# Optimization experiments

Hardware: AMD Instinct MI355X
Metric: run time of the kernel (lower is better)

Reference implementation:

```python
import jax, jax.numpy as jnp
from jax import lax
import numpy as np

D_MODEL = 1024
BATCH = 32
SEQ = 2048
DEPTH = 2
DEC_BATCH = 4
DEC_SEQ = 4096

GRID_W = 64
ATTN_HEADS = 8
ATTN_HEAD_DIM = 64
ATTN_WIDTH = ATTN_HEADS * ATTN_HEAD_DIM
WIN_ROWS = 8
WIN_COLS = 16
QBLK_COLS = 16
KBLK_COLS = QBLK_COLS + WIN_COLS
N_CBLK = GRID_W // QBLK_COLS
SSM_HEADS = 8
SSM_HEAD_DIM = 64
SSM_WIDTH = SSM_HEADS * SSM_HEAD_DIM
SSM_GROUPS = 2
SSM_STATE = 128
CONV_W = 5
CONV_DIM = SSM_WIDTH + 2 * SSM_GROUPS * SSM_STATE
CHUNK = 128
D_MIX = ATTN_WIDTH + SSM_WIDTH
D_IN_PROJ = 3 * ATTN_WIDTH + SSM_WIDTH + CONV_DIM + 2 * SSM_HEADS
SPLITS = [ATTN_WIDTH, 2 * ATTN_WIDTH, 3 * ATTN_WIDTH, 3 * ATTN_WIDTH + SSM_WIDTH,
          3 * ATTN_WIDTH + SSM_WIDTH + CONV_DIM]
D_FF = 2816
ALPHA = (2 * DEPTH) ** 0.25
BETA = (8 * DEPTH) ** -0.25
LN_EPS = 1e-5
RMS_EPS = 1e-6


def layer_norm(x, g, b):
    x32 = x.astype(jnp.float32)
    mu = jnp.mean(x32, axis=-1, keepdims=True)
    xc = x32 - mu
    var = jnp.mean(xc * xc, axis=-1, keepdims=True)
    y = xc * lax.rsqrt(var + LN_EPS) * g.astype(jnp.float32) + b.astype(jnp.float32)
    return y.astype(x.dtype)


def rms_norm(x, g):
    x32 = x.astype(jnp.float32)
    y = x32 * lax.rsqrt(jnp.mean(x32 * x32, axis=-1, keepdims=True) + RMS_EPS)
    return y * g.astype(jnp.float32)


def swiglu_ffn(x, w_gate, w_up, w_down):
    return (jax.nn.silu(x @ w_gate) * (x @ w_up)) @ w_down


def neighbourhood_attention(q, k, v, rpb):
    bsz, t, h, dh = q.shape
    rows = t // GRID_W
    kr = min(WIN_ROWS, rows)
    qcol = np.arange(GRID_W).reshape(N_CBLK, QBLK_COLS)
    kstart = np.clip(np.arange(N_CBLK) * QBLK_COLS - WIN_COLS // 2, 0, GRID_W - KBLK_COLS)
    kcol = kstart[:, None] + np.arange(KBLK_COLS)
    cstart = np.clip(qcol - WIN_COLS // 2, 0, GRID_W - WIN_COLS)
    col_valid = (kcol[:, None, :] >= cstart[:, :, None]) & (kcol[:, None, :] < cstart[:, :, None] + WIN_COLS)
    col_off = np.clip(kcol[:, None, :] - qcol[:, :, None] + WIN_COLS - 1, 0, 2 * WIN_COLS - 2)
    rpb_cols = jnp.where(col_valid, rpb[:, :, col_off].astype(jnp.float32), -jnp.inf)

    qg = q.reshape(bsz, rows, N_CBLK, QBLK_COLS, h, dh)
    kg_cols = k.reshape(bsz, rows, GRID_W, h, dh)[:, :, kcol]
    vg_cols = v.reshape(bsz, rows, GRID_W, h, dh)[:, :, kcol]

    def row_block(r):
        rs = jnp.clip(r - kr // 2, 0, rows - kr)
        k_blk = lax.dynamic_slice_in_dim(kg_cols, rs, kr, axis=1)
        v_blk = lax.dynamic_slice_in_dim(vg_cols, rs, kr, axis=1)
        q_blk = lax.dynamic_index_in_dim(qg, r, axis=1, keepdims=False)
        row_off = rs + jnp.arange(kr) - r + (WIN_ROWS - 1)
        bias = jnp.take(rpb_cols, row_off, axis=1).transpose(0, 2, 3, 1, 4)
        s = jnp.einsum('bjqhd,brjkhd->bhjqrk', q_blk, k_blk).astype(jnp.float32) + bias[None]
        p = jax.nn.softmax(s.reshape(s.shape[:4] + (kr * KBLK_COLS,)), axis=-1).reshape(s.shape)
        o = jnp.einsum('bhjqrk,brjkhd->bjqhd', p.astype(v.dtype), v_blk)
        return o.reshape(bsz, GRID_W, h, dh)

    out = lax.map(row_block, jnp.arange(rows))
    return jnp.moveaxis(out, 0, 1).reshape(bsz, t, h * dh)


def ssd_chunked(x, dt, a, b_mat, c_mat):
    bsz, t, h, p = x.shape
    g, n = b_mat.shape[2], b_mat.shape[3]
    e = h // g
    nc = t // CHUNK
    xd = (x.astype(jnp.float32) * dt[..., None]).reshape(bsz, nc, CHUNK, g, e, p)
    la = (dt * a).reshape(bsz, nc, CHUNK, g, e).transpose(0, 3, 4, 1, 2)
    a_cum = jnp.cumsum(la, axis=-1)
    bc = b_mat.astype(jnp.float32).reshape(bsz, nc, CHUNK, g, n)
    cc = c_mat.astype(jnp.float32).reshape(bsz, nc, CHUNK, g, n)
    cb = jnp.einsum('bclgn,bcsgn->bgcls', cc, bc)
    seg = a_cum[..., :, None] - a_cum[..., None, :]
    causal = np.tril(np.ones((CHUNK, CHUNK), dtype=bool))
    decay = jnp.exp(jnp.where(causal, seg, -jnp.inf))
    y_diag = jnp.einsum('bgcls,bgecls,bcsgep->bclgep', cb, decay, xd)
    decay_states = jnp.exp(a_cum[..., -1:] - a_cum)
    states = jnp.einsum('bclgn,bgecl,bclgep->bcgepn', bc, decay_states, xd)
    chunk_decay = jnp.exp(a_cum[..., -1])

    def step(hstate, inp):
        st, dec = inp
        return hstate * dec[..., None, None] + st, hstate

    _, prev = lax.scan(step, jnp.zeros_like(states[:, 0]),
                       (jnp.moveaxis(states, 1, 0), jnp.moveaxis(chunk_decay, 3, 0)))
    prev = jnp.moveaxis(prev, 0, 1)
    y_off = jnp.einsum('bclgn,bcgepn,bgecl->bclgep', cc, prev, jnp.exp(a_cum))
    return (y_diag + y_off).reshape(bsz, t, h, p)


def dwconv_centred(u, w, b):
    c = u.shape[-1]
    out = lax.conv_general_dilated(u, w[:, None, :].astype(u.dtype), window_strides=(1,),
                                   padding=[(CONV_W // 2, CONV_W // 2)],
                                   dimension_numbers=('NWC', 'WIO', 'NWC'), feature_group_count=c)
    return out + b


def ssd_mixer(z, xbc, dt_raw, conv_w, conv_b, dt_bias, a_log, d_skip, norm_g):
    bsz, t = z.shape[:2]
    xbc = jax.nn.silu(dwconv_centred(xbc, conv_w, conv_b))
    xs = xbc[..., :SSM_WIDTH].reshape(bsz, t, SSM_HEADS, SSM_HEAD_DIM)
    bm = xbc[..., SSM_WIDTH:SSM_WIDTH + SSM_GROUPS * SSM_STATE].reshape(bsz, t, SSM_GROUPS, SSM_STATE)
    cm = xbc[..., SSM_WIDTH + SSM_GROUPS * SSM_STATE:].reshape(bsz, t, SSM_GROUPS, SSM_STATE)
    dt = jax.nn.softplus(dt_raw.astype(jnp.float32).reshape(bsz, t, 2, SSM_HEADS) + dt_bias.astype(jnp.float32))
    a = -jnp.exp(a_log.astype(jnp.float32))
    y_f = ssd_chunked(xs, dt[:, :, 0], a[0], bm, cm)
    y_b = ssd_chunked(xs[:, ::-1], dt[:, ::-1, 1], a[1], bm[:, ::-1], cm[:, ::-1])[:, ::-1]
    y = y_f + y_b + d_skip.astype(jnp.float32)[:, None] * xs.astype(jnp.float32)
    y = y.reshape(bsz, t, SSM_WIDTH)
    return rms_norm(y * jax.nn.silu(z.astype(jnp.float32)), norm_g).astype(z.dtype)


def hybrid_mixer(x, w_in, conv_w, conv_b, dt_bias, a_log, d_skip, ssm_norm_g, attn_norm_g, rpb, w_out):
    bsz, t, _ = x.shape
    proj = x @ w_in
    q, k, v, z, xbc, dt_raw = jnp.split(proj, SPLITS, axis=-1)
    q = q.reshape(bsz, t, ATTN_HEADS, ATTN_HEAD_DIM) * (ATTN_HEAD_DIM ** -0.5)
    k = k.reshape(bsz, t, ATTN_HEADS, ATTN_HEAD_DIM)
    v = v.reshape(bsz, t, ATTN_HEADS, ATTN_HEAD_DIM)
    attn = rms_norm(neighbourhood_attention(q, k, v, rpb), attn_norm_g).astype(x.dtype)
    ssm = ssd_mixer(z, xbc, dt_raw, conv_w, conv_b, dt_bias, a_log, d_skip, ssm_norm_g)
    return jnp.concatenate([attn, ssm], axis=-1) @ w_out


def setup_inputs(seed: int = 0) -> dict:
    key = jax.random.key(seed)
    ks = jax.random.split(key, 26)
    nrm = lambda k, shape, s: jax.random.normal(k, shape, jnp.float32) * s
    dt0 = jnp.exp(jax.random.uniform(ks[10], (DEPTH, 2, SSM_HEADS), jnp.float32,
                                     minval=float(np.log(1e-3)), maxval=float(np.log(1e-1))))
    return {
        "x_prompt": nrm(ks[0], (BATCH, SEQ, D_MODEL), 1.0),
        "x_sample": nrm(ks[1], (DEC_BATCH, DEC_SEQ, D_MODEL), 1.0),
        "ffn1_w_gate": nrm(ks[2], (DEPTH, D_MODEL, D_FF), D_MODEL ** -0.5),
        "ffn1_w_up": nrm(ks[3], (DEPTH, D_MODEL, D_FF), D_MODEL ** -0.5),
        "ffn1_w_down": nrm(ks[4], (DEPTH, D_FF, D_MODEL), BETA * D_FF ** -0.5),
        "ln1_g": 1.0 + nrm(ks[5], (DEPTH, D_MODEL), 0.02),
        "ln1_b": nrm(ks[6], (DEPTH, D_MODEL), 0.02),
        "w_in": nrm(ks[7], (DEPTH, D_MODEL, D_IN_PROJ), D_MODEL ** -0.5),
        "conv_w": nrm(ks[8], (DEPTH, CONV_W, CONV_DIM), CONV_W ** -0.5),
        "conv_b": nrm(ks[9], (DEPTH, CONV_DIM), 0.01),
        "dt_bias": dt0 + jnp.log(-jnp.expm1(-dt0)),
        "a_log": jnp.log(jax.random.uniform(ks[11], (DEPTH, 2, SSM_HEADS), jnp.float32, minval=1.0, maxval=16.0)),
        "d_skip": 1.0 + nrm(ks[12], (DEPTH, SSM_HEADS), 0.02),
        "ssm_norm_g": 1.0 + nrm(ks[13], (DEPTH, SSM_WIDTH), 0.02),
        "attn_norm_g": 1.0 + nrm(ks[14], (DEPTH, ATTN_WIDTH), 0.02),
        "rpb": nrm(ks[15], (DEPTH, ATTN_HEADS, 2 * WIN_ROWS - 1, 2 * WIN_COLS - 1), 0.1),
        "w_out": nrm(ks[16], (DEPTH, D_MIX, D_MODEL), BETA * D_MIX ** -0.5),
        "ln2_g": 1.0 + nrm(ks[17], (DEPTH, D_MODEL), 0.02),
        "ln2_b": nrm(ks[18], (DEPTH, D_MODEL), 0.02),
        "ffn2_w_gate": nrm(ks[19], (DEPTH, D_MODEL, D_FF), D_MODEL ** -0.5),
        "ffn2_w_up": nrm(ks[20], (DEPTH, D_MODEL, D_FF), D_MODEL ** -0.5),
        "ffn2_w_down": nrm(ks[21], (DEPTH, D_FF, D_MODEL), BETA * D_FF ** -0.5),
        "ln3_g": 1.0 + nrm(ks[22], (DEPTH, D_MODEL), 0.02),
        "ln3_b": nrm(ks[23], (DEPTH, D_MODEL), 0.02),
    }


def reference(x_prompt, x_sample, ffn1_w_gate, ffn1_w_up, ffn1_w_down, ln1_g, ln1_b, w_in, conv_w, conv_b,
              dt_bias, a_log, d_skip, ssm_norm_g, attn_norm_g, rpb, w_out, ln2_g, ln2_b,
              ffn2_w_gate, ffn2_w_up, ffn2_w_down, ln3_g, ln3_b):
    def trunk(x):
        for l in range(DEPTH):
            x = layer_norm(ALPHA * x + 0.5 * swiglu_ffn(x, ffn1_w_gate[l], ffn1_w_up[l], ffn1_w_down[l]),
                           ln1_g[l], ln1_b[l])
            mix = hybrid_mixer(x, w_in[l], conv_w[l], conv_b[l], dt_bias[l], a_log[l], d_skip[l],
                               ssm_norm_g[l], attn_norm_g[l], rpb[l], w_out[l])
            x = layer_norm(ALPHA * x + mix, ln2_g[l], ln2_b[l])
            x = layer_norm(ALPHA * x + 0.5 * swiglu_ffn(x, ffn2_w_gate[l], ffn2_w_up[l], ffn2_w_down[l]),
                           ln3_g[l], ln3_b[l])
        return x

    y_prompt = trunk(x_prompt)
    y_sample = trunk(x_sample)
    return (y_prompt, y_sample)
```

## Files before the change

### kernel.hip

```cpp
#include <hip/hip_runtime.h>
#include <hip/hip_cooperative_groups.h>
#include <cstdio>
#include <cstdint>
namespace cg = cooperative_groups;
namespace pg8 {
#define PG8_LAS __attribute__((address_space(3)))
typedef unsigned short bf16_t;
typedef short bf16x8 __attribute__((ext_vector_type(8)));
typedef float f32x4 __attribute__((ext_vector_type(4)));
typedef unsigned u32x4 __attribute__((ext_vector_type(4)));
constexpr int BM = 256, BK = 64, HALF = 128, HTB = HALF * BK * 2  , STAGE_BYTES = 8 * HTB, NXCD = 8, WGM = 8;

__host__ __device__ __forceinline__ int lds_byte(int r, int c) { const int st = (r >> 4) * 2 + (c >> 5), rr = r & 15, cc = c & 31, ob = rr * 64 + cc * 2; return st * 1024 + (ob ^ (((ob >> 9) & 1) << 5)); }
__host__ __device__ __forceinline__ void stage_rc(int b, int& R, int& C) { const int st = b / 1024, sb = b % 1024, swz = sb ^ (((sb >> 9) & 1) << 5); R = (st >> 1) * 16 + swz / 64; C = (st & 1) * 32 + (swz % 64) / 2; }
__host__ __device__ __forceinline__ int perm32(int rho) { const int n = rho >> 4, i = rho & 15; return 8 * (i >> 2) + 4 * n + (i & 3); }

struct Unit { int pm, pn; };
struct Gemm { const bf16_t* A; const bf16_t* Bt; int M, N, K; };

struct StaticOrder {
    int nM, nN, nwg, G, c;
    __host__ __device__ void init(int M, int N, int G_, int c_) { nM = M / BM; nN = N / BM; nwg = nM * nN; G = G_; c = c_; }
    __host__ __device__ bool next(int i, Unit& u) const {
        const long L = (long)i * G + c; if (L >= nwg) return false;
// ... 407 lines not shown
        __syncthreads();
        for (int i = 0; i < 32; ++i) {
            const int ti = dir == 0 ? i : 31 - i;
            const float d = Lw[10272 + ti], dtv = Lw[10240 + ti], xv = Lw[8192 + ti * 64 + p], xdt = xv * dtv;
            float y = 0.f;
#pragma unroll
            for (int k4 = 0; k4 < 8; ++k4) { const f32x4 bv = *(const LAS f32x4*)(Lw + ti * 128 + 32 * nq + 4 * k4), cv = *(const LAS f32x4*)(Lw + 4096 + ti * 128 + 32 * nq + 4 * k4);
#pragma unroll
                for (int e = 0; e < 4; ++e) { s[4 * k4 + e] = s[4 * k4 + e] * d + xdt * bv[e]; y += s[4 * k4 + e] * cv[e]; } }
            y += __shfl_xor(y, 16); y += __shfl_xor(y, 32);
            if (nq == 0) atomicAdd(Y + (size_t)(s0 + tbase + ti) * 512 + h * 64 + p, y + (dir == 0 ? dskip * xv : 0.f));
        }
    }
}

__device__ __forceinline__ void attn_naive_unit(int m, int wave, int lane, const bf16* QKV, const float* rpb, const float* gattn, bf16* MIX, LAS float* Ps, volatile LAS float* exch, int parity) {
    const int h = wave; int s0, T; seq_of_row(m, s0, T);
    const int tl = m - s0, r = tl >> 6, qc = tl & 63, rows = T >> 6;
    const int cstart = min(max(qc - 8, 0), 48), rs = min(max(r - 4, 0), rows - 8);
    float q[64];
    { const bf16* qp = QKV + (size_t)m * 1536 + h * 64;
#pragma unroll
      for (int i = 0; i < 8; ++i) { const u32x4 v = *(const u32x4*)(qp + 8 * i); q[8 * i] = bf_lo(v.x); q[8 * i + 1] = bf_hi(v.x); q[8 * i + 2] = bf_lo(v.y); q[8 * i + 3] = bf_hi(v.y);
          q[8 * i + 4] = bf_lo(v.z); q[8 * i + 5] = bf_hi(v.z); q[8 * i + 6] = bf_lo(v.w); q[8 * i + 7] = bf_hi(v.w); } }
    float sc[2];
#pragma unroll
    for (int k2 = 0; k2 < 2; ++k2) { const int kk = lane + 64 * k2, kri = kk >> 4, kci = kk & 15; const int kt = s0 + (rs + kri) * 64 + cstart + kci;
        const bf16* kp = QKV + (size_t)kt * 1536 + 512 + h * 64; float d = 0.f;
#pragma unroll
        for (int i = 0; i < 8; ++i) { const u32x4 v = *(const u32x4*)(kp + 8 * i);
            d += q[8 * i] * bf_lo(v.x) + q[8 * i + 1] * bf_hi(v.x) + q[8 * i + 2] * bf_lo(v.y) + q[8 * i + 3] * bf_hi(v.y) + q[8 * i + 4] * bf_lo(v.z) + q[8 * i + 5] * bf_hi(v.z) + q[8 * i + 6] * bf_lo(v.w) + q[8 * i + 7] * bf_hi(v.w); }
        sc[k2] = d + rpb[h * 465 + (rs + kri - r + 7) * 31 + (cstart + kci - qc + 15)]; }
    const float mx = wave_max(fmaxf(sc[0], sc[1]));
    const float p0 = __expf(sc[0] - mx), p1 = __expf(sc[1] - mx);
    const float inv = 1.f / wave_sum(p0 + p1);
    Ps[lane] = p0 * inv; Ps[lane + 64] = p1 * inv;
    LDS_WAIT(); asm volatile("" ::: "memory");
    float o = 0.f; const bf16* vbase = QKV + 1024 + h * 64 + lane;
#pragma unroll 4
    for (int kk = 0; kk < 128; kk += 4) { const f32x4 pv = *(const LAS f32x4*)(Ps + kk); const int kt = s0 + (rs + (kk >> 4)) * 64 + cstart + (kk & 15);
#pragma unroll
        for (int e = 0; e < 4; ++e) o += pv[e] * bf2f(vbase[(size_t)(kt + e) * 1536]); }
    const float ssq = wave_sum(o * o);
    if (lane == 0) exch[parity * 8 + h] = ssq;
    __syncthreads();
    float tot = 0.f;
#pragma unroll
    for (int i = 0; i < 8; ++i) tot += exch[parity * 8 + i];
    const float scl = 1.f / sqrtf(tot * (1.f / 512.f) + RMS_EPS);
    MIX[(size_t)m * 1024 + h * 64 + lane] = f2bf(o * scl * gattn[h * 64 + lane]);
}


typedef short bf16x8v __attribute__((ext_vector_type(8)));
typedef short s16x4v __attribute__((ext_vector_type(4)));
#define MFMA16(a, b, c) __builtin_amdgcn_mfma_f32_16x16x32_bf16((a), (b), (c), 0, 0, 0)
constexpr int VPITCH = 144, VHEAD = 512 * VPITCH;
__device__ __forceinline__ void attn_fast_unit(int u, const bf16* QKV, const float* TB  , const float* gattn, bf16* MIX, float* SSQA, LAS unsigned char* lds, int tid, int wave, int lane) {
    const int hp = u / 1280, gr = u % 1280;
    int s0, rows, r;
    if (gr < 1024) { s0 = (gr >> 5) * 2048; r = gr & 31; rows = 32; } else { const int g2 = gr - 1024; s0 = MPROMPT + (g2 >> 6) * 4096; r = g2 & 63; rows = 64; }
    const int rs = min(max(r - 4, 0), rows - 8);
    __syncthreads();
    { u32x4 v[16];
#pragma unroll
      for (int i = 0; i < 16; ++i) { const int id = i * 512 + tid, c = id & 7, key = (id >> 3) & 511, hh = id >> 12;
          v[i] = *(const u32x4*)(QKV + (size_t)(s0 + rs * 64 + key) * 1536 + 1024 + (2 * hp + hh) * 64 + 8 * c); }
#pragma unroll
      for (int i = 0; i < 16; ++i) { const int id = i * 512 + tid, c = id & 7, key = (id >> 3) & 511, hh = id >> 12;
          *(LAS u32x4*)(lds + hh * VHEAD + key * VPITCH + 16 * c) = v[i]; } }
    __syncthreads();
    const int hh = wave >> 2, j = wave & 3, h = 2 * hp + hh, fr = lane & 15, fq = lane >> 4;
    const int kstart = j == 0 ? 0 : (j == 1 ? 8 : (j == 2 ? 24 : 32));
    const int qtok = s0 + r * 64 + 16 * j + fr;
    const bf16x8v q0 = *(const bf16x8v*)(QKV + (size_t)qtok * 1536 + h * 64 + 8 * fq), q1 = *(const bf16x8v*)(QKV + (size_t)qtok * 1536 + h * 64 + 32 + 8 * fq);
    f32x4 sacc[16];
    const float* tb = TB + (size_t)((h * 4 + j) * 15 + (rs - r + 7)) * 512 + fr * 32 + 4 * fq;
#pragma unroll
    for (int kt = 0; kt < 16; ++kt) { const int kri = kt >> 1; const size_t ktok = (size_t)(s0 + (rs + kri) * 64 + kstart + 16 * (kt & 1) + fr);
        const bf16x8v k0 = *(const bf16x8v*)(QKV + ktok * 1536 + 512 + h * 64 + 8 * fq), k1 = *(const bf16x8v*)(QKV + ktok * 1536 + 512 + h * 64 + 32 + 8 * fq);
        f32x4 a = {0.f, 0.f, 0.f, 0.f}; a = MFMA16(k0, q0, a); a = MFMA16(k1, q1, a);
        sacc[kt] = a + *(const f32x4*)(tb + kri * 512 + 16 * (kt & 1)); }
    float mx = -INFINITY;
#pragma unroll
    for (int kt = 0; kt < 16; ++kt) mx = fmaxf(mx, fmaxf(fmaxf(sacc[kt][0], sacc[kt][1]), fmaxf(sacc[kt][2], sacc[kt][3])));
    mx = fmaxf(mx, __shfl_xor(mx, 16)); mx = fmaxf(mx, __shfl_xor(mx, 32));
    float l = 0.f;
#pragma unroll
    for (int kt = 0; kt < 16; ++kt) {
#pragma unroll
        for (int i = 0; i < 4; ++i) { const float pz = __builtin_amdgcn_exp2f(sacc[kt][i] - mx); sacc[kt][i] = pz; l += pz; } }
    l += __shfl_xor(l, 16); l += __shfl_xor(l, 32);
    f32x4 o[4];
#pragma unroll
    for (int dt = 0; dt < 4; ++dt) o[dt] = (f32x4){0.f, 0.f, 0.f, 0.f};
    const LAS unsigned char* vb = lds + hh * VHEAD + (kstart + 4 * fq + ((lane & 15) >> 2)) * VPITCH + 8 * (lane & 3);
#pragma unroll
    for (int ks = 0; ks < 8; ++ks) {
        u32x4 pw; pw.x = pkbf(sacc[2 * ks][0], sacc[2 * ks][1]); pw.y = pkbf(sacc[2 * ks][2], sacc[2 * ks][3]); pw.z = pkbf(sacc[2 * ks + 1][0], sacc[2 * ks + 1][1]); pw.w = pkbf(sacc[2 * ks + 1][2], sacc[2 * ks + 1][3]);
        const bf16x8v pf = __builtin_bit_cast(bf16x8v, pw);
#pragma unroll
        for (int dt = 0; dt < 4; ++dt) {
            const s16x4v lo = __builtin_amdgcn_ds_read_tr16_b64_v4i16((LAS s16x4v*)(vb + ks * 64 * VPITCH + 32 * dt));
            const s16x4v hi = __builtin_amdgcn_ds_read_tr16_b64_v4i16((LAS s16x4v*)(vb + (ks * 64 + 16) * VPITCH + 32 * dt));
            const bf16x8v vf = __builtin_shufflevector(lo, hi, 0, 1, 2, 3, 4, 5, 6, 7);
            o[dt] = MFMA16(vf, pf, o[dt]); } }
    const float inv = 1.f / l; float ssq = 0.f;
#pragma unroll
    for (int dt = 0; dt < 4; ++dt) { o[dt] = o[dt] * inv; ssq += (o[dt][0] * o[dt][0] + o[dt][1] * o[dt][1]) + (o[dt][2] * o[dt][2] + o[dt][3] * o[dt][3]); }
    ssq += __shfl_xor(ssq, 16); ssq += __shfl_xor(ssq, 32);
    if (fq == 0) atomicAdd(SSQA + qtok, ssq);
#pragma unroll
    for (int dt = 0; dt < 4; ++dt) { const f32x4 gv = *(const f32x4*)(gattn + h * 64 + 16 * dt + 4 * fq); const f32x4 ov = o[dt] * gv;
        u32x2 w; w.x = pkbf(ov[0], ov[1]); w.y = pkbf(ov[2], ov[3]); *(u32x2*)(MIX + (size_t)qtok * 1024 + h * 64 + 16 * dt + 4 * fq) = w; }
}

typedef float f32x16 __attribute__((ext_vector_type(16)));
#define MFMA32(a, b, c) __builtin_amdgcn_mfma_f32_32x32x16_bf16((a), (b), (c), 0, 0, 0)
constexpr float LOG2E = 1.4426950408889634f;
constexpr int TPITCH = 272;
__device__ __forceinline__ void conv_item(int it, const bf16* RAW, const float* DTraw, const float* cw, const float* cb, const float* dt_bias, const float* a_log,
                                          bf16* XT, bf16* BT, bf16* BTOK, bf16* CTOK, float* CUM, float* DTA, float* WST, LAS unsigned char* lds, int tid, int wave, int lane) {
    const int ck = it >> 3, sl = it & 7, m0 = ck * 128; int s0, T; seq_of_row(m0, s0, T); const int tl0 = m0 - s0;
    const int cg = tid & 15, tg = tid >> 4, c0 = 128 * sl + 8 * cg;
    float x[8][8];
#pragma unroll
    for (int i = 0; i < 8; ++i) { const int tt = tl0 + 4 * tg - 2 + i; u32x4 v = {0u, 0u, 0u, 0u};
        if (tt >= 0 && tt < T) v = *(const u32x4*)(RAW + (size_t)(s0 + tt) * 1024 + c0);
        x[i][0] = bf_lo(v.x); x[i][1] = bf_hi(v.x); x[i][2] = bf_lo(v.y); x[i][3] = bf_hi(v.y); x[i][4] = bf_lo(v.z); x[i][5] = bf_hi(v.z); x[i][6] = bf_lo(v.w); x[i][7] = bf_hi(v.w); }
    float o[4][8];
    { const f32x4 b0 = *(const f32x4*)(cb + c0), b1 = *(const f32x4*)(cb + c0 + 4);
#pragma unroll
      for (int tk = 0; tk < 4; ++tk) { o[tk][0] = b0[0]; o[tk][1] = b0[1]; o[tk][2] = b0[2]; o[tk][3] = b0[3]; o[tk][4] = b1[0]; o[tk][5] = b1[1]; o[tk][6] = b1[2]; o[tk][7] = b1[3]; }
#pragma unroll
      for (int j = 0; j < 5; ++j) { const f32x4 w0 = *(const f32x4*)(cw + j * 1024 + c0), w1 = *(const f32x4*)(cw + j * 1024 + c0 + 4);
#pragma unroll
          for (int tk = 0; tk < 4; ++tk) { o[tk][0] += x[tk + j][0] * w0[0]; o[tk][1] += x[tk + j][1] * w0[1]; o[tk][2] += x[tk + j][2] * w0[2]; o[tk][3] += x[tk + j][3] * w0[3];
              o[tk][4] += x[tk + j][4] * w1[0]; o[tk][5] += x[tk + j][5] * w1[1]; o[tk][6] += x[tk + j][6] * w1[2]; o[tk][7] += x[tk + j][7] * w1[3]; } }
#pragma unroll
      for (int tk = 0; tk < 4; ++tk)
#pragma unroll
          for (int e = 0; e < 8; ++e) o[tk][e] = silu_f(o[tk][e]); }
    __syncthreads();
    if (sl >= 4) { bf16* dst = (sl < 6 ? BTOK : CTOK) + (size_t)(m0 + 4 * tg) * 256 + 128 * (sl & 1) + 8 * cg;
#pragma unroll
        for (int tk = 0; tk < 4; ++tk) { u32x4 w; w.x = pkbf(o[tk][0], o[tk][1]); w.y = pkbf(o[tk][2], o[tk][3]); w.z = pkbf(o[tk][4], o[tk][5]); w.w = pkbf(o[tk][6], o[tk][7]); *(u32x4*)(dst + (size_t)tk * 256) = w; } }
    if (sl < 6) {
#pragma unroll
        for (int e = 0; e < 8; ++e) { u32x2 w; w.x = pkbf(o[0][e], o[1][e]); w.y = pkbf(o[2][e], o[3][e]); *(LAS u32x2*)(lds + (8 * cg + e) * TPITCH + 8 * tg) = w; }
        __syncthreads();
        bf16* dbase = sl < 4 ? XT + ((size_t)ck * 16 + 4 * sl) * 4096 : BT + ((size_t)ck * 8 + 4 * (sl - 4)) * 4096;
#pragma unroll
        for (int i = 0; i < 4; ++i) { const int r_ = tid & 31, pc = (tid >> 5) & 15;
            *(u32x4*)(dbase + (size_t)i * 4096 + (pc * 32 + r_) * 8) = *(const LAS u32x4*)(lds + (32 * i + r_) * TPITCH + 16 * pc); }
    }
    if (sl == 0) {
#pragma unroll
        for (int q = 0; q < 2; ++q) { const int sr = 2 * wave + q, dir = sr >> 3;
            const float a = -expf(a_log[sr]) * LOG2E, bias = dt_bias[sr];
            const float dt0 = softplus_f(DTraw[(size_t)(m0 + 2 * lane) * 16 + sr] + bias), dt1 = softplus_f(DTraw[(size_t)(m0 + 2 * lane + 1) * 16 + sr] + bias);
            const float v0 = dt0 * a, v1 = dt1 * a; float inc = v0 + v1;
#pragma unroll
            for (int ofs = 1; ofs < 64; ofs <<= 1) { const float t = __shfl_up(inc, ofs); if (lane >= ofs) inc += t; }
            const float excl = inc - (v0 + v1), total = __shfl(inc, 63);
            float c0_, c1_;
            if (dir == 0) { c0_ = excl + v0; c1_ = inc; } else { c0_ = total - excl; c1_ = total - excl - v0; }
            const float tot = total;
            const size_t off = ((size_t)ck * 16 + sr) * 128 + 2 * lane;
            *(pg8::f32x2e*)(CUM + off) = (pg8::f32x2e){c0_, c1_}; *(pg8::f32x2e*)(DTA + off) = (pg8::f32x2e){dt0, dt1};
            ((unsigned*)WST)[off >> 1] = pkbf(__builtin_amdgcn_exp2f(tot - c0_) * dt0, __builtin_amdgcn_exp2f(tot - c1_) * dt1); }
    }
}
struct S12Ops { bf16x8v bf[8]; u32x4 xr[8]; u32x4 w[8]; };
__device__ __forceinline__ void s12_load(S12Ops& o, int ck, int g, int h, int sr, int pt, int nt, int r, int hh, const bf16* XT, const bf16* BT, const bf16* WSTb) {
    const bf16* bp = BT + ((size_t)ck * 8 + 4 * g + nt) * 4096 + (hh * 32 + r) * 8;
    const bf16* xp = XT + ((size_t)ck * 16 + 2 * h + pt) * 4096 + (hh * 32 + r) * 8;
    const bf16* wp = WSTb + ((size_t)ck * 16 + sr) * 128 + 8 * hh;
#pragma unroll
    for (int kk = 0; kk < 8; ++kk) { o.bf[kk] = *(const bf16x8v*)(bp + kk * 512); o.xr[kk] = *(const u32x4*)(xp + kk * 512); o.w[kk] = *(const u32x4*)(wp + 16 * kk); }
}
__device__ __forceinline__ void s12_unit(int u, const bf16* XT, const bf16* BT, const float* CUM, const bf16* WSTb, bf16* PREV, int wave, int lane) {
    int b, h, dir, c0, nc;
    if (u < 64) { b = u >> 4; h = (u & 15) >> 1; dir = u & 1; c0 = 512 + b * 32; nc = 32; } else { const int v = u - 64; b = v >> 4; h = (v & 15) >> 1; dir = v & 1; c0 = b * 16; nc = 16; }
    const int g = h >> 2, sr = dir * 8 + h, pt = wave >> 2, nt = wave & 3, r = lane & 31, hh = lane >> 5;
    f32x16 prev;
#pragma unroll
    for (int i = 0; i < 16; ++i) prev[i] = 0.f;
    S12Ops cur; s12_load(cur, dir == 0 ? c0 : c0 + nc - 1, g, h, sr, pt, nt, r, hh, XT, BT, WSTb);
    for (int ci = 0; ci < nc; ++ci) { const int ck = dir == 0 ? c0 + ci : c0 + nc - 1 - ci;
        S12Ops nxt; { const int cin = ci + 1 < nc ? ci + 1 : ci; s12_load(nxt, dir == 0 ? c0 + cin : c0 + nc - 1 - cin, g, h, sr, pt, nt, r, hh, XT, BT, WSTb); }
        const float cd = __builtin_amdgcn_exp2f(CUM[((size_t)ck * 16 + sr) * 128 + (dir == 0 ? 127 : 0)]);
        bf16* pp = PREV + (((size_t)ck * 8 + h) * 2 + dir) * 8192 + pt * 4096 + r * 8 + 4 * hh;
#pragma unroll
        for (int q = 0; q < 4; ++q) { u32x2 w; w.x = pkbf(prev[4 * q], prev[4 * q + 1]); w.y = pkbf(prev[4 * q + 2], prev[4 * q + 3]);
            *(u32x2*)(pp + ((2 * nt + (q >> 1)) * 2 + (q & 1)) * 256) = w; }
        f32x16 st;
#pragma unroll
        for (int i = 0; i < 16; ++i) st[i] = 0.f;
#pragma unroll
        for (int kk = 0; kk < 8; ++kk) { const u32x4 xr = cur.xr[kk], wv = cur.w[kk];
            u32x4 xw; xw.x = pkbf(bf_lo(xr.x) * bf_lo(wv.x), bf_hi(xr.x) * bf_hi(wv.x)); xw.y = pkbf(bf_lo(xr.y) * bf_lo(wv.y), bf_hi(xr.y) * bf_hi(wv.y));
            xw.z = pkbf(bf_lo(xr.z) * bf_lo(wv.z), bf_hi(xr.z) * bf_hi(wv.z)); xw.w = pkbf(bf_lo(xr.w) * bf_lo(wv.w), bf_hi(xr.w) * bf_hi(wv.w));
            st = MFMA32(cur.bf[kk], __builtin_bit_cast(bf16x8v, xw), st); }
        prev = prev * cd + st;
        cur = nxt;
    }
}
constexpr int S3_BM = 0, S3_CM = 34816, S3_XT = 69632, S3_CUM = 139264, S3_DT = 143360;
__device__ __forceinline__ void s3_unit(int u, const bf16* XT, const bf16* BTOK, const bf16* CTOK, const float* CUM, const float* DTA, const bf16* PREV, const bf16* Zb, const float* d_skip, const float* gssm,
                                        bf16* MIX, float* SSQS, LAS unsigned char* lds, int tid, int wave, int lane_) {
    int lane = lane_; asm volatile("" : "+v"(lane));
    const int ck = u >> 1, g = u & 1, m0 = ck * 128;
    __syncthreads();
    { asm volatile("" : "+v"(tid));
      u32x4 vb[4], vc[4], vx[8];
#pragma unroll
      for (int i = 0; i < 4; ++i) { const int id = i * 512 + tid, row = id >> 4, pc = id & 15; vb[i] = *(const u32x4*)(BTOK + (size_t)(m0 + row) * 256 + 128 * g + 8 * pc); vc[i] = *(const u32x4*)(CTOK + (size_t)(m0 + row) * 256 + 128 * g + 8 * pc); }
#pragma unroll
      for (int i = 0; i < 8; ++i) { const int r_ = tid & 31, pc = (tid >> 5) & 15; vx[i] = *(const u32x4*)(XT + ((size_t)ck * 16 + 8 * g + i) * 4096 + (pc * 32 + r_) * 8); }
      const int a4 = tid & 255, hl_ = a4 >> 6, dr_ = (a4 >> 5) & 1, e4 = a4 & 31;
      const f32x4 vs = *(const f32x4*)((tid < 256 ? CUM : DTA) + ((size_t)ck * 16 + dr_ * 8 + 4 * g + hl_) * 128 + 4 * e4);
#pragma unroll
      for (int i = 0; i < 4; ++i) { const int id = i * 512 + tid, row = id >> 4, pc = id & 15; *(LAS u32x4*)(lds + S3_BM + row * TPITCH + 16 * pc) = vb[i]; *(LAS u32x4*)(lds + S3_CM + row * TPITCH + 16 * pc) = vc[i]; }
#pragma unroll
      for (int i = 0; i < 8; ++i) { const int r_ = tid & 31, pc = (tid >> 5) & 15; *(LAS u32x4*)(lds + S3_XT + (32 * i + r_) * TPITCH + 16 * pc) = vx[i]; }
      *(LAS f32x4*)(lds + (tid < 256 ? S3_CUM : S3_DT) + ((hl_ * 2 + dr_) * 128 + 4 * e4) * 4) = vs; }
    __syncthreads();
    const int hl = wave >> 1, half = wave & 1, h = 4 * g + hl, r = lane & 31, hh = lane >> 5;
    const float dskip = d_skip[h];
    const LAS float* cumf = (const LAS float*)(lds + S3_CUM) + (hl * 2) * 128; const LAS float* cumb = cumf + 128;
    const LAS float* dtf = (const LAS float*)(lds + S3_DT) + (hl * 2) * 128; const LAS float* dtb = dtf + 128;
    for (int lbi = 0; lbi < 2; ++lbi) { const int lb = 2 * half + lbi, l = 32 * lb + r;
        const float Af_l = cumf[l], Sb_l = cumb[l];
        bf16x8v cf[8];
#pragma unroll
        for (int kk = 0; kk < 8; ++kk) cf[kk] = *(const LAS bf16x8v*)(lds + S3_CM + l * TPITCH + 32 * kk + 16 * hh);
        f32x16 yacc[2];
#pragma unroll
        for (int pb = 0; pb < 2; ++pb)
#pragma unroll
            for (int i = 0; i < 16; ++i) yacc[pb][i] = 0.f;
#pragma unroll
        for (int sb = 0; sb < 4; ++sb) {
            f32x16 cbt;
#pragma unroll
            for (int i = 0; i < 16; ++i) cbt[i] = 0.f;
#pragma unroll
            for (int kk = 0; kk < 8; ++kk) { const bf16x8v bmf = *(const LAS bf16x8v*)(lds + S3_BM + (32 * sb + r) * TPITCH + 32 * kk + 16 * hh); cbt = MFMA32(bmf, cf[kk], cbt); }
#pragma unroll
            for (int q = 0; q < 4; ++q) { const int sbase = 32 * sb + 8 * q + 4 * hh;
                const f32x4 af = *(const LAS f32x4*)(cumf + sbase), sbv = *(const LAS f32x4*)(cumb + sbase), df = *(const LAS f32x4*)(dtf + sbase), db = *(const LAS f32x4*)(dtb + sbase);
#pragma unroll
                for (int e = 0; e < 4; ++e) { const int sidx = sbase + e;
                    const float fw = sidx <= l ? __builtin_amdgcn_exp2f(Af_l - af[e]) * df[e] : 0.f;
                    const float bw = sidx >= l ? __builtin_amdgcn_exp2f(Sb_l - sbv[e]) * db[e] : 0.f;
                    cbt[4 * q + e] = cbt[4 * q + e] * (fw + bw) + (sidx == l ? dskip : 0.f); } }
#pragma unroll
            for (int ks = 0; ks < 2; ++ks) {
                u32x4 gw_; gw_.x = pkbf(cbt[8 * ks], cbt[8 * ks + 1]); gw_.y = pkbf(cbt[8 * ks + 2], cbt[8 * ks + 3]); gw_.z = pkbf(cbt[8 * ks + 4], cbt[8 * ks + 5]); gw_.w = pkbf(cbt[8 * ks + 6], cbt[8 * ks + 7]);
                const bf16x8v gf = __builtin_bit_cast(bf16x8v, gw_);
#pragma unroll
                for (int pb = 0; pb < 2; ++pb) { const LAS unsigned char* xa = lds + S3_XT + (64 * hl + 32 * pb + r) * TPITCH + 2 * (32 * sb + 16 * ks + 4 * hh);
                    const s16x4v lo = *(const LAS s16x4v*)xa, hi = *(const LAS s16x4v*)(xa + 16);
                    yacc[pb] = MFMA32(__builtin_shufflevector(lo, hi, 0, 1, 2, 3, 4, 5, 6, 7), gf, yacc[pb]); } }
        }
#pragma unroll
        for (int dir = 0; dir < 2; ++dir) { const float el = __builtin_amdgcn_exp2f(dir == 0 ? Af_l : Sb_l);
#pragma unroll
            for (int pb = 0; pb < 2; ++pb) { f32x16 ua;
#pragma unroll
                for (int i = 0; i < 16; ++i) ua[i] = 0.f;
                const bf16* pp = PREV + (((size_t)ck * 8 + h) * 2 + dir) * 8192 + pb * 4096 + (hh * 32 + r) * 8;
#pragma unroll
                for (int kk = 0; kk < 8; ++kk) { const bf16x8v pf = *(const bf16x8v*)(pp + kk * 512); ua = MFMA32(pf, cf[kk], ua); }
                yacc[pb] = yacc[pb] + ua * el; } }
        const size_t mrow = (size_t)(m0 + l); float ssq = 0.f;
#pragma unroll
        for (int pb = 0; pb < 2; ++pb)
#pragma unroll
            for (int q = 0; q < 4; ++q) { const int pc = h * 64 + 32 * pb + 8 * q + 4 * hh; const u32x2 zv = *(const u32x2*)(Zb + mrow * 512 + pc); const f32x4 gv = *(const f32x4*)(gssm + pc);
                const float v0 = yacc[pb][4 * q] * silu_f(bf_lo(zv.x)), v1 = yacc[pb][4 * q + 1] * silu_f(bf_hi(zv.x)), v2 = yacc[pb][4 * q + 2] * silu_f(bf_lo(zv.y)), v3 = yacc[pb][4 * q + 3] * silu_f(bf_hi(zv.y));
                ssq += (v0 * v0 + v1 * v1) + (v2 * v2 + v3 * v3);
                u32x2 w; w.x = pkbf(v0 * gv[0], v1 * gv[1]); w.y = pkbf(v2 * gv[2], v3 * gv[3]); *(u32x2*)(MIX + mrow * 1024 + 512 + pc) = w; }
        ssq += __shfl_xor(ssq, 32);
        if (hh == 0) atomicAdd(SSQS + mrow, ssq);
    }
}

__device__ __forceinline__ void gate_norm_row(int m, int lane, const float* Y, const bf16* Z, const float* g, bf16* MIX) {
    const f32x4 y0 = *(const f32x4*)(Y + (size_t)m * 512 + 8 * lane), y1 = *(const f32x4*)(Y + (size_t)m * 512 + 8 * lane + 4);
    const u32x4 zv = *(const u32x4*)(Z + (size_t)m * 512 + 8 * lane);
    float v[8] = {y0[0] * silu_f(bf_lo(zv.x)), y0[1] * silu_f(bf_hi(zv.x)), y0[2] * silu_f(bf_lo(zv.y)), y0[3] * silu_f(bf_hi(zv.y)),
                  y1[0] * silu_f(bf_lo(zv.z)), y1[1] * silu_f(bf_hi(zv.z)), y1[2] * silu_f(bf_lo(zv.w)), y1[3] * silu_f(bf_hi(zv.w))};
    float ss = 0.f;
#pragma unroll
    for (int e = 0; e < 8; ++e) ss += v[e] * v[e];
    const float scl = 1.f / sqrtf(wave_sum(ss) * (1.f / 512.f) + RMS_EPS);
    const f32x4 g0 = *(const f32x4*)(g + 8 * lane), g1 = *(const f32x4*)(g + 8 * lane + 4);
    u32x4 w; w.x = pkbf(v[0] * scl * g0[0], v[1] * scl * g0[1]); w.y = pkbf(v[2] * scl * g0[2], v[3] * scl * g0[3]);
    w.z = pkbf(v[4] * scl * g1[0], v[5] * scl * g1[1]); w.w = pkbf(v[6] * scl * g1[2], v[7] * scl * g1[3]);
    *(u32x4*)(MIX + (size_t)m * 1024 + 512 + 8 * lane) = w;
}

#define FRESH_IDS() int tid = threadIdx.x; asm volatile("" : "+v"(tid)); int G = gridDim.x, bx = blockIdx.x; asm volatile("" : "+s"(G), "+s"(bx)); \
    const int lane = tid & 63, wave = __builtin_amdgcn_readfirstlane(tid >> 6), gw = bx * NWAVES + wave, NGW = G * NWAVES; (void)gw; (void)lane; (void)NGW; \
    unsigned char* ws = KWS(); float* out = KOUT(); (void)out; \
    bf16* XB = (bf16*)(ws + WS_XB); bf16* Hb = (bf16*)(ws + WS_H); bf16* QKV = (bf16*)(ws + WS_QKV); bf16* Zb = (bf16*)(ws + WS_Z); bf16* RAW = (bf16*)(ws + WS_RAW); \
    float* Yb = (float*)(ws + WS_Y); float* DTb = (float*)(ws + WS_DT); (void)XB; (void)Hb; (void)QKV; (void)Zb; (void)RAW; (void)Yb; (void)DTb
template <int l> __device__ __forceinline__ void layer_body(LAS unsigned char* lds) {
    cg::grid_group grid = cg::this_grid();
        { FRESH_IDS(); pg8::Gemm g{XB, (const bf16*)(ws + WS_W + (size_t)l * W_LAYER + OW_GU1), M, NGU, D}; pg8::StaticOrder S; S.init(M, NGU, (int)gridDim.x, (int)blockIdx.x); pg8::EpiSwiGLU E{Hb, FF};
          pg8::gemm_phase<pg8::EpiSwiGLU, pg8::StaticOrder, true, true>(lds, g, S, E); }
        grid.sync();
        { FRESH_IDS(); pg8::Gemm g{Hb, (const bf16*)(ws + WS_W + (size_t)l * W_LAYER + OW_D1), M, D, FF}; pg8::StaticOrder S; S.init(M, D, (int)gridDim.x, (int)blockIdx.x);
          pg8::EpiResidBf E{XB, 0.5f};
          pg8::gemm_phase<pg8::EpiResidBf, pg8::StaticOrder, true, true>(lds, g, S, E); }
        grid.sync();
        { FRESH_IDS(); const float* g_ = KIN(5) + l * D; const float* b_ = KIN(6) + l * D;
          for (int m = gw; m < M; m += NGW) ln_row_bf(XB + (size_t)m * D, nullptr, g_, b_, lane);
          const f32x4 z4 = {0.f, 0.f, 0.f, 0.f};
          f32x4* sz = (f32x4*)(ws + WS_SSQ); for (int i = bx * NT + tid; i < 2 * M / 4; i += G * NT) sz[i] = z4; }
        grid.sync();
        { FRESH_IDS(); pg8::Gemm g{XB, (const bf16*)(ws + WS_W + (size_t)l * W_LAYER + OW_IN), M, NIN, D}; pg8::StaticOrder S; S.init(M, NIN, (int)gridDim.x, (int)blockIdx.x); pg8::EpiProj E{QKV, Zb, RAW, DTb};
          pg8::gemm_phase<pg8::EpiProj, pg8::StaticOrder, true, true>(lds, g, S, E); }
        grid.sync();
#ifndef MIXREP
#define MIXREP 1
#endif
        for (int rep = 0; rep < MIXREP; ++rep) {
        if (rep > 0) { { FRESH_IDS(); const f32x4 z4 = {0.f, 0.f, 0.f, 0.f}; f32x4* sz = (f32x4*)(ws + WS_SSQ); for (int i = bx * NT + tid; i < 2 * M / 4; i += G * NT) sz[i] = z4; } grid.sync(); }
        { FRESH_IDS();
          for (int it = bx; it < 640 * 8; it += G)
              conv_item(it, RAW, DTb, KIN(8) + (size_t)l * 5 * 1024, KIN(9) + l * 1024, KIN(10) + l * 16, KIN(11) + l * 16, (bf16*)(ws + WS_XT), (bf16*)(ws + WS_BT), (bf16*)(ws + WS_BTOK), (bf16*)(ws + WS_CTOK),
                        (float*)(ws + WS_CUM), (float*)(ws + WS_DTA), (float*)(ws + WS_WST), lds, tid, wave, lane);
          { const int per = (5120 + G - 1) / G; const int u0 = bx * per, u1 = min(u0 + per, 5120);
            for (int u = u0; u < u1; ++u) attn_fast_unit(u, QKV, (const float*)(ws + WS_TB) + (size_t)l * 8 * 4 * 15 * 512, KIN(14) + l * 512, (bf16*)out, (float*)(ws + WS_SSQ), lds, tid, wave, lane); } }
        grid.sync();
        { FRESH_IDS();
          for (int i = 0; i < 3; ++i) { int u = bx + i * G; if (G == 256 && i == 2) u = (bx >= 64 && bx < 128) ? 512 + bx - 64 : 576; if (u >= 576) break;
              s12_unit(u, (const bf16*)(ws + WS_XT), (const bf16*)(ws + WS_BT), (const float*)(ws + WS_CUM), (const bf16*)(ws + WS_WST), (bf16*)(ws + WS_PREV), wave, lane); } }
        grid.sync();
        { FRESH_IDS();
          for (int u = bx; u < 1280; u += G)
              s3_unit(u, (const bf16*)(ws + WS_XT), (const bf16*)(ws + WS_BTOK), (const bf16*)(ws + WS_CTOK), (const float*)(ws + WS_CUM), (const float*)(ws + WS_DTA), (const bf16*)(ws + WS_PREV), Zb,
                      KIN(12) + l * 8, KIN(13) + l * 512, (bf16*)out, (float*)(ws + WS_SSQ) + M, lds, tid, wave, lane); }
        grid.sync();
        }
        { FRESH_IDS(); const float* ssq = (const float*)(ws + WS_SSQ);
          for (int m = gw; m < M; m += NGW) { const float sa = 1.f / sqrtf(ssq[m] * (1.f / 512.f) + RMS_EPS), ss = 1.f / sqrtf(ssq[M + m] * (1.f / 512.f) + RMS_EPS);
              u32x4* rowp = (u32x4*)((bf16*)out + (size_t)m * 1024) + lane;
#pragma unroll
              for (int hf = 0; hf < 2; ++hf) { const float f = hf ? ss : sa; u32x4 v = rowp[64 * hf];
                  v.x = pkbf(bf_lo(v.x) * f, bf_hi(v.x) * f); v.y = pkbf(bf_lo(v.y) * f, bf_hi(v.y) * f); v.z = pkbf(bf_lo(v.z) * f, bf_hi(v.z) * f); v.w = pkbf(bf_lo(v.w) * f, bf_hi(v.w) * f); rowp[64 * hf] = v; } } }
        grid.sync();
        { FRESH_IDS(); pg8::Gemm g{(const bf16*)out, (const bf16*)(ws + WS_W + (size_t)l * W_LAYER + OW_OUT), M, D, D}; pg8::StaticOrder S; S.init(M, D, (int)gridDim.x, (int)blockIdx.x); pg8::EpiResidBf E{XB, 1.0f};
          pg8::gemm_phase<pg8::EpiResidBf, pg8::StaticOrder, true, true>(lds, g, S, E); }
        grid.sync();
        { FRESH_IDS(); const float* g_ = KIN(17) + l * D; const float* b_ = KIN(18) + l * D;
          for (int m = gw; m < M; m += NGW) ln_row_bf(XB + (size_t)m * D, nullptr, g_, b_, lane); }
        grid.sync();
        { FRESH_IDS(); pg8::Gemm g{XB, (const bf16*)(ws + WS_W + (size_t)l * W_LAYER + OW_GU2), M, NGU, D}; pg8::StaticOrder S; S.init(M, NGU, (int)gridDim.x, (int)blockIdx.x); pg8::EpiSwiGLU E{Hb, FF};
          pg8::gemm_phase<pg8::EpiSwiGLU, pg8::StaticOrder, true, true>(lds, g, S, E); }
        grid.sync();
        { FRESH_IDS(); pg8::Gemm g{Hb, (const bf16*)(ws + WS_W + (size_t)l * W_LAYER + OW_D2), M, D, FF}; pg8::StaticOrder S; S.init(M, D, (int)gridDim.x, (int)blockIdx.x); pg8::EpiResidBf E{XB, 0.5f};
          pg8::gemm_phase<pg8::EpiResidBf, pg8::StaticOrder, true, true>(lds, g, S, E); }
        grid.sync();
        { FRESH_IDS(); const float* g_ = KIN(22) + l * D; const float* b_ = KIN(23) + l * D;
          for (int m = gw; m < M; m += NGW) ln_row_bf(XB + (size_t)m * D, l == 1 ? out + (size_t)m * D : nullptr, g_, b_, lane); }
        if (l == 0) grid.sync();
}

__global__ void __launch_bounds__(NT, 2) fwd_mega(Params P) {
    extern __shared__ __attribute__((aligned(16))) unsigned char lds_raw[];
    LAS unsigned char* lds = (LAS unsigned char*)lds_raw;
    cg::grid_group grid = cg::this_grid();
    { FRESH_IDS(); LAS float* scr = (LAS float*)(lds + wave * 16384);
      for (int it = gw; it < 2 * IT_LAYER; it += NGW) prologue_item(ws, it, scr, lane);
      { float* TBw = (float*)(ws + WS_TB);
        for (int i = bx * NT + tid; i < 2 * 8 * 4 * 15 * 512; i += G * NT) { const int kc = i & 31, q = (i >> 5) & 15; int t = i >> 9; const int ro = t % 15; t /= 15; const int j = t & 3; t >>= 2; const int h = t & 7, l = t >> 3;
            const int kstart = j == 0 ? 0 : (j == 1 ? 8 : (j == 2 ? 24 : 32)), qcol = 16 * j + q, kcol = kstart + kc, cst = min(max(qcol - 8, 0), 48);
            const bool valid = kcol >= cst && kcol < cst + 16;
            TBw[i] = valid ? 1.4426950408889634f * KIN(15)[((l * 8 + h) * 15 + ro) * 31 + (kcol - qcol + 15)] : -INFINITY; } }
      for (int m = gw; m < M; m += NGW) { const float* src = m < MPROMPT ? KIN(0) + (size_t)m * D : KIN(1) + (size_t)(m - MPROMPT) * D; row_to_bf16(src, XB + (size_t)m * D, lane); } }
    grid.sync();

    layer_body<0>(lds);
    layer_body<1>(lds);
}

extern "C" void kernel_launch(void* const* d_in, const int* in_sizes, int n_in, void* d_out, int out_size, void* d_ws, size_t ws_size, hipStream_t stream) {
    static int grid_blocks = 0;
    if (grid_blocks == 0) {
        if (n_in != 24 || out_size != M * D || ws_size < WS_END) { fprintf(stderr, "kernel_launch: unexpected shapes (n_in %d out %d ws %zu)\n", n_in, out_size, ws_size); grid_blocks = -1; return; }
        int dev = 0, cus = 0, per_cu = 0;
        (void)hipGetDevice(&dev); (void)hipDeviceGetAttribute(&cus, hipDeviceAttributeMultiprocessorCount, dev);
        if (hipFuncSetAttribute((const void*)fwd_mega, hipFuncAttributeMaxDynamicSharedMemorySize, LDS_BYTES) != hipSuccess) { fprintf(stderr, "kernel_launch: hipFuncSetAttribute failed\n"); grid_blocks = -1; return; }
        if (hipOccupancyMaxActiveBlocksPerMultiprocessor(&per_cu, (const void*)fwd_mega, NT, LDS_BYTES) != hipSuccess || per_cu < 1) { fprintf(stderr, "kernel_launch: occupancy query gave %d\n", per_cu); per_cu = 1; }
        (void)hipGetLastError();
        grid_blocks = cus * per_cu;
    }
    if (grid_blocks < 0) return;
    Params p{};
    for (int i = 0; i < 24; ++i) p.in[i] = (const float*)d_in[i];
    p.out = (float*)d_out; p.ws = (unsigned char*)d_ws;
    void* args[] = {&p};
    hipError_t e = hipLaunchCooperativeKernel((const void*)fwd_mega, dim3(grid_blocks), dim3(NT), args, LDS_BYTES, stream);
    if (e != hipSuccess) fprintf(stderr, "cooperative launch failed: %s (grid %d)\n", hipGetErrorString(e), grid_blocks);
}
```

Baseline: 9.653 ms.

## Replace cooperative grid.sync with hierarchical per-XCD atomic barrier

Swaps every grid-wide cooperative-groups sync in the layer body for a custom two-level barrier. Blocks first arrive on a per-XCD counter, then one representative per XCD arrives on a top-level counter. The goal is to cut cross-die atomic traffic and barrier latency across the many phase boundaries in the persistent megakernel. In exchange it adds a memset of the barrier words before each launch, a timeout escape path, and depends on a hardware register read for the XCC id, with correctness risk if that id or the ordering assumptions are wrong.

```diff
diff --git a/kernel.hip b/kernel.hip
--- a/kernel.hip
+++ b/kernel.hip
@@ -733,49 +733,116 @@
     *(u32x4*)(MIX + (size_t)m * 1024 + 512 + 8 * lane) = w;
 }
 
+#define XB_TMO      128
+#define XB_XCNT(j)  (256  + 64 * (j))
+#define XB_XSUB(j)  (1280 + 64 * (j))
+#define XB_XGEN(j)  (2304 + 64 * (j))
+#define XB_TOP      3328
+#define XB_TOPGEN   3392
+#define XCD_BAR_WORDS 3456
+#define XB_SPIN_CAP (1u << 18)
+
+__device__ __forceinline__ unsigned xb_ld(unsigned* p)              { return __hip_atomic_load(p, __ATOMIC_RELAXED, __HIP_MEMORY_SCOPE_AGENT); }
+__device__ __forceinline__ unsigned xb_add(unsigned* p, unsigned v) { return __hip_atomic_fetch_add(p, v, __ATOMIC_RELAXED, __HIP_MEMORY_SCOPE_AGENT); }
+__device__ __forceinline__ unsigned xb_xcc_id() { return (unsigned)__builtin_amdgcn_s_getreg((3 << 11) | 20) & 0xFu; }
+#define XB_SPIN(cond, bar) do { unsigned _sp = 0; while (cond) { __builtin_amdgcn_s_sleep(1); \
+    if ((++_sp & 255u) == 0u) { if (xb_ld(&(bar)[XB_TMO])) break; if (_sp > XB_SPIN_CAP) { atomicAdd(&(bar)[XB_TMO], 1u); break; } } } } while (0)
+
+struct XcdBarrier {
+    unsigned* bar; unsigned x;
+    volatile LAS unsigned* st;
+};
+
+__device__ __forceinline__ XcdBarrier xcd_barrier_post(unsigned* bar, volatile LAS unsigned* st) {
+    XcdBarrier b; b.bar = bar; b.x = xb_xcc_id(); b.st = st;
+    if (threadIdx.x == 0) (void)xb_add(&bar[XB_XCNT(b.x)], 1u);
+    return b;
+}
+__device__ __forceinline__ void xcd_barrier_complete(unsigned* bar, unsigned x, unsigned& nloc, unsigned& nx) {
+    const unsigned G = gridDim.x * gridDim.y * gridDim.z;
+    unsigned sum, cnt, mine, sp = 0u;
+    for (;;) {
+        sum = 0u; cnt = 0u; mine = 0u;
+#pragma unroll
+        for (unsigned j = 0; j < 16; ++j) { const unsigned c = xb_ld(&bar[XB_XCNT(j)]); sum += c; cnt += (c > 0u) ? 1u : 0u; mine = (j == x) ? c : mine; }
+        if (sum == G) break;
+        __builtin_amdgcn_s_sleep(1);
+        if ((++sp & 255u) == 0u) { if (xb_ld(&bar[XB_TMO])) break; if (sp > XB_SPIN_CAP) { atomicAdd(&bar[XB_TMO], 1u); break; } }
+    }
+    nloc = mine > 0u ? mine : 1u; nx = cnt > 0u ? cnt : 1u;
+}
+
+__device__ __forceinline__ void xcd_barrier(const XcdBarrier& b) {
+    asm volatile("s_waitcnt vmcnt(0)" ::: "memory");
+    __syncthreads();
+    if (threadIdx.x == 0) {
+        unsigned* bar = b.bar;
+        __builtin_amdgcn_s_waitcnt(0);
+        unsigned nloc = b.st[0], nx = b.st[1];
+        if (nloc == 0u) { xcd_barrier_complete(bar, b.x, nloc, nx); b.st[0] = nloc; b.st[1] = nx; }
+        const unsigned old = xb_add(&bar[XB_XSUB(b.x)], 1u);
+        const unsigned gen = old / nloc;
+        if (old + 1u == (gen + 1u) * nloc) {
+            __builtin_amdgcn_fence(__ATOMIC_RELEASE, "agent");
+            asm volatile("s_waitcnt vmcnt(0)" ::: "memory");
+            const unsigned og = xb_add(&bar[XB_TOP], 1u);
+            const unsigned tg = og / nx;
+            if (og + 1u == (tg + 1u) * nx) xb_add(&bar[XB_TOPGEN], 1u);
+            else XB_SPIN(xb_ld(&bar[XB_TOPGEN]) == tg, bar);
+            __builtin_amdgcn_fence(__ATOMIC_ACQUIRE, "agent");
+            xb_add(&bar[XB_XGEN(b.x)], 1u);
+            asm volatile("s_waitcnt vmcnt(0)" ::: "memory");
+        } else {
+            XB_SPIN(xb_ld(&bar[XB_XGEN(b.x)]) == gen, bar);
+            __builtin_amdgcn_fence(__ATOMIC_ACQUIRE, "agent");
+            asm volatile("s_waitcnt vmcnt(0)" ::: "memory");
+        }
+    }
+    __syncthreads();
+}
+
 #define FRESH_IDS() int tid = threadIdx.x; asm volatile("" : "+v"(tid)); int G = gridDim.x, bx = blockIdx.x; asm volatile("" : "+s"(G), "+s"(bx)); \
     const int lane = tid & 63, wave = __builtin_amdgcn_readfirstlane(tid >> 6), gw = bx * NWAVES + wave, NGW = G * NWAVES; (void)gw; (void)lane; (void)NGW; \
     unsigned char* ws = KWS(); float* out = KOUT(); (void)out; \
     bf16* XB = (bf16*)(ws + WS_XB); bf16* Hb = (bf16*)(ws + WS_H); bf16* QKV = (bf16*)(ws + WS_QKV); bf16* Zb = (bf16*)(ws + WS_Z); bf16* RAW = (bf16*)(ws + WS_RAW); \
     float* Yb = (float*)(ws + WS_Y); float* DTb = (float*)(ws + WS_DT); (void)XB; (void)Hb; (void)QKV; (void)Zb; (void)RAW; (void)Yb; (void)DTb
-template <int l> __device__ __forceinline__ void layer_body(LAS unsigned char* lds) {
-    cg::grid_group grid = cg::this_grid();
+template <int l> __device__ __forceinline__ void layer_body(LAS unsigned char* lds, const XcdBarrier& xb) {
         { FRESH_IDS(); pg8::Gemm g{XB, (const bf16*)(ws + WS_W + (size_t)l * W_LAYER + OW_GU1), M, NGU, D}; pg8::StaticOrder S; S.init(M, NGU, (int)gridDim.x, (int)blockIdx.x); pg8::EpiSwiGLU E{Hb, FF};
           pg8::gemm_phase<pg8::EpiSwiGLU, pg8::StaticOrder, true, true>(lds, g, S, E); }
-        grid.sync();
+        xcd_barrier(xb);
         { FRESH_IDS(); pg8::Gemm g{Hb, (const bf16*)(ws + WS_W + (size_t)l * W_LAYER + OW_D1), M, D, FF}; pg8::StaticOrder S; S.init(M, D, (int)gridDim.x, (int)blockIdx.x);
           pg8::EpiResidBf E{XB, 0.5f};
           pg8::gemm_phase<pg8::EpiResidBf, pg8::StaticOrder, true, true>(lds, g, S, E); }
-        grid.sync();
+        xcd_barrier(xb);
         { FRESH_IDS(); const float* g_ = KIN(5) + l * D; const float* b_ = KIN(6) + l * D;
           for (int m = gw; m < M; m += NGW) ln_row_bf(XB + (size_t)m * D, nullptr, g_, b_, lane);
           const f32x4 z4 = {0.f, 0.f, 0.f, 0.f};
           f32x4* sz = (f32x4*)(ws + WS_SSQ); for (int i = bx * NT + tid; i < 2 * M / 4; i += G * NT) sz[i] = z4; }
-        grid.sync();
+        xcd_barrier(xb);
         { FRESH_IDS(); pg8::Gemm g{XB, (const bf16*)(ws + WS_W + (size_t)l * W_LAYER + OW_IN), M, NIN, D}; pg8::StaticOrder S; S.init(M, NIN, (int)gridDim.x, (int)blockIdx.x); pg8::EpiProj E{QKV, Zb, RAW, DTb};
           pg8::gemm_phase<pg8::EpiProj, pg8::StaticOrder, true, true>(lds, g, S, E); }
-        grid.sync();
+        xcd_barrier(xb);
 #ifndef MIXREP
 #define MIXREP 1
 #endif
         for (int rep = 0; rep < MIXREP; ++rep) {
-        if (rep > 0) { { FRESH_IDS(); const f32x4 z4 = {0.f, 0.f, 0.f, 0.f}; f32x4* sz = (f32x4*)(ws + WS_SSQ); for (int i = bx * NT + tid; i < 2 * M / 4; i += G * NT) sz[i] = z4; } grid.sync(); }
+        if (rep > 0) { { FRESH_IDS(); const f32x4 z4 = {0.f, 0.f, 0.f, 0.f}; f32x4* sz = (f32x4*)(ws + WS_SSQ); for (int i = bx * NT + tid; i < 2 * M / 4; i += G * NT) sz[i] = z4; } xcd_barrier(xb); }
         { FRESH_IDS();
           for (int it = bx; it < 640 * 8; it += G)
               conv_item(it, RAW, DTb, KIN(8) + (size_t)l * 5 * 1024, KIN(9) + l * 1024, KIN(10) + l * 16, KIN(11) + l * 16, (bf16*)(ws + WS_XT), (bf16*)(ws + WS_BT), (bf16*)(ws + WS_BTOK), (bf16*)(ws + WS_CTOK),
                         (float*)(ws + WS_CUM), (float*)(ws + WS_DTA), (float*)(ws + WS_WST), lds, tid, wave, lane);
           { const int per = (5120 + G - 1) / G; const int u0 = bx * per, u1 = min(u0 + per, 5120);
             for (int u = u0; u < u1; ++u) attn_fast_unit(u, QKV, (const float*)(ws + WS_TB) + (size_t)l * 8 * 4 * 15 * 512, KIN(14) + l * 512, (bf16*)out, (float*)(ws + WS_SSQ), lds, tid, wave, lane); } }
-        grid.sync();
+        xcd_barrier(xb);
         { FRESH_IDS();
           for (int i = 0; i < 3; ++i) { int u = bx + i * G; if (G == 256 && i == 2) u = (bx >= 64 && bx < 128) ? 512 + bx - 64 : 576; if (u >= 576) break;
               s12_unit(u, (const bf16*)(ws + WS_XT), (const bf16*)(ws + WS_BT), (const float*)(ws + WS_CUM), (const bf16*)(ws + WS_WST), (bf16*)(ws + WS_PREV), wave, lane); } }
-        grid.sync();
+        xcd_barrier(xb);
         { FRESH_IDS();
           for (int u = bx; u < 1280; u += G)
               s3_unit(u, (const bf16*)(ws + WS_XT), (const bf16*)(ws + WS_BTOK), (const bf16*)(ws + WS_CTOK), (const float*)(ws + WS_CUM), (const float*)(ws + WS_DTA), (const bf16*)(ws + WS_PREV), Zb,
                       KIN(12) + l * 8, KIN(13) + l * 512, (bf16*)out, (float*)(ws + WS_SSQ) + M, lds, tid, wave, lane); }
-        grid.sync();
+        xcd_barrier(xb);
         }
         { FRESH_IDS(); const float* ssq = (const float*)(ws + WS_SSQ);
           for (int m = gw; m < M; m += NGW) { const float sa = 1.f / sqrtf(ssq[m] * (1.f / 512.f) + RMS_EPS), ss = 1.f / sqrtf(ssq[M + m] * (1.f / 512.f) + RMS_EPS);
@@ -783,28 +850,32 @@
 #pragma unroll
               for (int hf = 0; hf < 2; ++hf) { const float f = hf ? ss : sa; u32x4 v = rowp[64 * hf];
                   v.x = pkbf(bf_lo(v.x) * f, bf_hi(v.x) * f); v.y = pkbf(bf_lo(v.y) * f, bf_hi(v.y) * f); v.z = pkbf(bf_lo(v.z) * f, bf_hi(v.z) * f); v.w = pkbf(bf_lo(v.w) * f, bf_hi(v.w) * f); rowp[64 * hf] = v; } } }
-        grid.sync();
+        xcd_barrier(xb);
         { FRESH_IDS(); pg8::Gemm g{(const bf16*)out, (const bf16*)(ws + WS_W + (size_t)l * W_LAYER + OW_OUT), M, D, D}; pg8::StaticOrder S; S.init(M, D, (int)gridDim.x, (int)blockIdx.x); pg8::EpiResidBf E{XB, 1.0f};
           pg8::gemm_phase<pg8::EpiResidBf, pg8::StaticOrder, true, true>(lds, g, S, E); }
-        grid.sync();
+        xcd_barrier(xb);
         { FRESH_IDS(); const float* g_ = KIN(17) + l * D; const float* b_ = KIN(18) + l * D;
           for (int m = gw; m < M; m += NGW) ln_row_bf(XB + (size_t)m * D, nullptr, g_, b_, lane); }
-        grid.sync();
+        xcd_barrier(xb);
         { FRESH_IDS(); pg8::Gemm g{XB, (const bf16*)(ws + WS_W + (size_t)l * W_LAYER + OW_GU2), M, NGU, D}; pg8::StaticOrder S; S.init(M, NGU, (int)gridDim.x, (int)blockIdx.x); pg8::EpiSwiGLU E{Hb, FF};
           pg8::gemm_phase<pg8::EpiSwiGLU, pg8::StaticOrder, true, true>(lds, g, S, E); }
-        grid.sync();
+        xcd_barrier(xb);
         { FRESH_IDS(); pg8::Gemm g{Hb, (const bf16*)(ws + WS_W + (size_t)l * W_LAYER + OW_D2), M, D, FF}; pg8::StaticOrder S; S.init(M, D, (int)gridDim.x, (int)blockIdx.x); pg8::EpiResidBf E{XB, 0.5f};
           pg8::gemm_phase<pg8::EpiResidBf, pg8::StaticOrder, true, true>(lds, g, S, E); }
-        grid.sync();
+        xcd_barrier(xb);
         { FRESH_IDS(); const float* g_ = KIN(22) + l * D; const float* b_ = KIN(23) + l * D;
           for (int m = gw; m < M; m += NGW) ln_row_bf(XB + (size_t)m * D, l == 1 ? out + (size_t)m * D : nullptr, g_, b_, lane); }
-        if (l == 0) grid.sync();
+        if (l == 0) xcd_barrier(xb);
 }
 
 __global__ void __launch_bounds__(NT, 2) fwd_mega(Params P) {
     extern __shared__ __attribute__((aligned(16))) unsigned char lds_raw[];
     LAS unsigned char* lds = (LAS unsigned char*)lds_raw;
     cg::grid_group grid = cg::this_grid();
+    volatile LAS unsigned* bst = (volatile LAS unsigned*)(lds + LDS_BYTES - 64);
+    if (threadIdx.x < 2) bst[threadIdx.x] = 0u;
+    __syncthreads();
+    const XcdBarrier xb = xcd_barrier_post((unsigned*)KWS(), bst);
     { FRESH_IDS(); LAS float* scr = (LAS float*)(lds + wave * 16384);
       for (int it = gw; it < 2 * IT_LAYER; it += NGW) prologue_item(ws, it, scr, lane);
       { float* TBw = (float*)(ws + WS_TB);
@@ -815,8 +886,8 @@
       for (int m = gw; m < M; m += NGW) { const float* src = m < MPROMPT ? KIN(0) + (size_t)m * D : KIN(1) + (size_t)(m - MPROMPT) * D; row_to_bf16(src, XB + (size_t)m * D, lane); } }
     grid.sync();
 
-    layer_body<0>(lds);
-    layer_body<1>(lds);
+    layer_body<0>(lds, xb);
+    layer_body<1>(lds, xb);
 }
 
 extern "C" void kernel_launch(void* const* d_in, const int* in_sizes, int n_in, void* d_out, int out_size, void* d_ws, size_t ws_size, hipStream_t stream) {
@@ -831,6 +902,7 @@
         grid_blocks = cus * per_cu;
     }
     if (grid_blocks < 0) return;
+    if (hipMemsetAsync(d_ws, 0, 65536, stream) != hipSuccess) { fprintf(stderr, "kernel_launch: memset of the barrier words failed\n"); return; }
     Params p{};
     for (int i = 0; i < 24; ++i) p.in[i] = (const float*)d_in[i];
     p.out = (float*)d_out; p.ws = (unsigned char*)d_ws;
```

Result: faster. 9.286 ms (-3.8%).
